# Performance work log

Measured on AMD Instinct MI355X. Metric: run time of the kernel, lower is better.

## Reference

```python
import math
import jax, jax.numpy as jnp
from jax import lax
import numpy as np

D_MODEL = 1024
BATCH = 4
SEQ = 8192
DEPTH = 2

N_MEM = 256
D_HYENA = 256
RW_HEADS = 6
RW_HEAD_DIM = 64
D_RWKV = RW_HEADS * RW_HEAD_DIM
GDN_HEADS = 6
GDN_HEAD_DIM = 64
D_GDN = GDN_HEADS * GDN_HEAD_DIM
D_MIX = D_HYENA + D_RWKV + D_GDN
HY_SHORT = 3
HY_BANDS = 16
HY_EMB = 1 + 2 * HY_BANDS
HY_FFN = 64
HY_FAST_DECAY = 0.3
HY_SLOW_DECAY = 1.5
HY_TARGET = 1e-2
RW_LORA_W = 64
RW_LORA_A = 64
RW_LORA_G = 128
RW_DECAY_SCALE = 0.606531
RW_GN_EPS = 64e-5
GDN_SHORT = 3
GDN_CHUNK = 64
XA_HEADS = 4
XA_HEAD_DIM = D_MODEL // XA_HEADS
D_FF = 2816
NORM_EPS = 1e-6
HY_COLS = 3 * D_HYENA
RW_COLS = 3 * D_RWKV + 2 * RW_LORA_W + 2 * RW_LORA_A + RW_LORA_G
GDN_COLS = 4 * D_GDN + 4 * GDN_HEADS
IN_COLS = HY_COLS + RW_COLS + GDN_COLS


def _split(t, sizes):
    return jnp.split(t, np.cumsum(sizes)[:-1].tolist(), axis=-1)


def rmsnorm(x, g, eps=NORM_EPS):
    xf = x.astype(jnp.float32)
    y = xf * lax.rsqrt(jnp.mean(xf * xf, axis=-1, keepdims=True) + eps)
    return (y * g.astype(jnp.float32)).astype(x.dtype)


def l2norm_heads(t, heads, eps=1e-6):
    B_, L, D = t.shape
    th = t.reshape(B_, L, heads, D // heads)
    th = th * lax.rsqrt(jnp.sum(th * th, axis=-1, keepdims=True) + eps)
    return th.reshape(B_, L, D)


def swiglu(x, w1, w3, w2):
    return (jax.nn.silu(x @ w1) * (x @ w3)) @ w2


def depthwise_conv(u, w):
    K = w.shape[0]
    return lax.conv_general_dilated(u, w[:, None, :].astype(u.dtype), window_strides=(1,),
                                    padding=[(K // 2, K // 2)],
                                    dimension_numbers=("NWC", "WIO", "NWC"),
                                    feature_group_count=u.shape[-1])


def token_shift(u, mu_prev, mu_next):
    prev = jnp.pad(u, ((0, 0), (1, 0), (0, 0)))[:, :-1]
    nxt = jnp.pad(u, ((0, 0), (0, 1), (0, 0)))[:, 1:]
    return u + mu_prev * (prev - u) + mu_next * (nxt - u)


def hyena_positional_features(L):
    t = jnp.linspace(0.0, 1.0, L, dtype=jnp.float32)[:, None]
    ang = 2.0 * math.pi * jnp.arange(L, dtype=jnp.float32)[:, None] / L
    bands = jnp.linspace(1e-4, HY_BANDS - 1, HY_BANDS, dtype=jnp.float32)[None, :]
    z = jnp.concatenate([t, jnp.cos(bands * ang), -jnp.sin(bands * ang)], axis=-1)
    return z, t


def hyena_filter(z, t, freq, w1, b1, w2, b2, w3, decay):
    f32 = jnp.float32
    freq = freq.astype(f32)
    h = jnp.sin(freq * (z @ w1.astype(f32) + b1.astype(f32)))
    h = jnp.sin(freq * (h @ w2.astype(f32) + b2.astype(f32)))
    h = (h @ w3.astype(f32)) * jnp.exp(-t * decay.astype(f32))
    h_fwd, h_bwd = h[:, :D_HYENA], h[:, D_HYENA:]
    kern = jnp.concatenate([h_fwd, jnp.zeros_like(h_fwd[:1]), h_bwd[:0:-1]], axis=0)
    return kern / jnp.sum(jnp.abs(kern), axis=0, keepdims=True)


def two_sided_long_conv(u, kern):
    L = u.shape[1]
    uf = jnp.fft.rfft(u.astype(jnp.float32), n=2 * L, axis=1)
    kf = jnp.fft.rfft(kern, n=2 * L, axis=0)
    return jnp.fft.irfft(uf * kf[None], n=2 * L, axis=1)[:, :L]


def hyena_mixer(p, kern, conv_w, conv_b, bias):
    p = depthwise_conv(p, conv_w) + conv_b
    x0, x1, v = _split(p, (D_HYENA, D_HYENA, D_HYENA))
    u = x1 * v
    y = two_sided_long_conv(u, kern).astype(u.dtype) + bias * u
    return x0 * y


def rwkv7_scan(r, w, k, v, a, b, reverse):
    B_, L, D = r.shape

    def to_heads(t):
        return t.reshape(B_, L, RW_HEADS, RW_HEAD_DIM).transpose(1, 0, 2, 3)

    def step(S, inp):
        r_t, w_t, k_t, v_t, a_t, b_t = inp
        sa = jnp.einsum("bhij,bhj->bhi", S, a_t)
        S = S * w_t[:, :, None, :] + sa[..., None] * b_t[:, :, None, :] + v_t[..., None] * k_t[:, :, None, :]
        return S, jnp.einsum("bhij,bhj->bhi", S, r_t)

    S0 = jnp.zeros((B_, RW_HEADS, RW_HEAD_DIM, RW_HEAD_DIM), jnp.float32)
    _, ys = lax.scan(step, S0, tuple(to_heads(t) for t in (r, w, k, v, a, b)), reverse=reverse)
    return ys.transpose(1, 0, 2, 3).reshape(B_, L, D)


def head_groupnorm(y, w, b, heads, eps):
    B_, L, D = y.shape
    yh = y.reshape(B_, L, heads, D // heads)
    mu = jnp.mean(yh, axis=-1, keepdims=True)
    var = jnp.mean(jnp.square(yh - mu), axis=-1, keepdims=True)
    return ((yh - mu) * lax.rsqrt(var + eps)).reshape(B_, L, D) * w + b


def rwkv7_mixer(p, mu_prev, mu_next, w_lora, w0, a_lora, a0, g_lora, k_k, k_a, r_k, gn_w, gn_b):
    f32 = jnp.float32
    p = token_shift(p, mu_prev, mu_next).astype(f32)
    r, k, v, lw_f, lw_b, la_f, la_b, lg = _split(
        p, (D_RWKV, D_RWKV, D_RWKV, RW_LORA_W, RW_LORA_W, RW_LORA_A, RW_LORA_A, RW_LORA_G))
    gate = jax.nn.sigmoid(lg) @ g_lora.astype(f32)
    kk = l2norm_heads(k * k_k, RW_HEADS)
    y = 0.0
    for d, (lw, la, rev) in enumerate(((lw_f, la_f, False), (lw_b, la_b, True))):
        log_w = -RW_DECAY_SCALE * jax.nn.sigmoid(w0[d] + jnp.tanh(lw) @ w_lora[d].astype(f32))
        a = jax.nn.sigmoid(a0[d] + la @ a_lora[d].astype(f32))
        k_d = k * (1.0 + (a - 1.0) * k_a)
        y = y + rwkv7_scan(r, jnp.exp(log_w), k_d, v, -kk, kk * a, rev)
    y = head_groupnorm(y, gn_w, gn_b, RW_HEADS, RW_GN_EPS)
    B_, L, _ = r.shape
    bonus = jnp.sum((r * k * r_k).reshape(B_, L, RW_HEADS, RW_HEAD_DIM), axis=-1, keepdims=True)
    y = y + (bonus * v.reshape(B_, L, RW_HEADS, RW_HEAD_DIM)).reshape(B_, L, D_RWKV)
    return y * gate


def chunk_gated_delta(q, k, v, g, beta):
    B_, L, H, N = q.shape
    C = GDN_CHUNK
    n = L // C

    def chunks(t):
        return t.reshape(B_, n, C, H, -1).transpose(0, 3, 1, 2, 4)

    def chunks_s(t):
        return t.reshape(B_, n, C, H).transpose(0, 3, 1, 2)

    qc, kc, vc = chunks(q), chunks(k), chunks(v)
    gc = jnp.cumsum(chunks_s(g), axis=-1)
    bc = chunks_s(beta)
    idx = jnp.arange(C)
    causal = idx[:, None] >= idx[None, :]
    decay = jnp.exp(jnp.where(causal, gc[..., :, None] - gc[..., None, :], -jnp.inf))
    kb = kc * bc[..., None]
    lower = jnp.einsum("bhncd,bhnsd->bhncs", kb, kc) * decay
    rhs = jnp.concatenate([vc * bc[..., None], kb * jnp.exp(gc)[..., None]], axis=-1)
    sol = lax.linalg.triangular_solve(lower, rhs, left_side=True, lower=True, unit_diagonal=True)
    u_c, w_c = sol[..., :N], sol[..., N:]
    attn = jnp.einsum("bhncd,bhnsd->bhncs", qc, kc) * decay
    q_dec = qc * jnp.exp(gc)[..., None]
    g_last = gc[..., -1]
    k_end = kc * jnp.exp(g_last[..., None] - gc)[..., None]

    def step(S, inp):
        u_i, w_i, attn_i, q_i, k_i, gl = inp
        v_new = u_i - jnp.einsum("bhcd,bhde->bhce", w_i, S)
        o_i = jnp.einsum("bhcd,bhde->bhce", q_i, S) + jnp.einsum("bhcs,bhse->bhce", attn_i, v_new)
        S = S * jnp.exp(gl)[..., None, None] + jnp.einsum("bhcd,bhce->bhde", k_i, v_new)
        return S, o_i

    xs = tuple(jnp.moveaxis(t, 2, 0) for t in (u_c, w_c, attn, q_dec, k_end, g_last))
    S0 = jnp.zeros((B_, H, N, N), jnp.float32)
    _, o = lax.scan(step, S0, xs)
    return o.transpose(1, 0, 3, 2, 4).reshape(B_, L, H, N)


def gdn_mixer(p, conv_w, a_log, dt_bias, norm_w):
    f32 = jnp.float32
    qkv, zg, a_f, a_b, b_f, b_b = _split(
        p, (3 * D_GDN, D_GDN, GDN_HEADS, GDN_HEADS, GDN_HEADS, GDN_HEADS))
    qkv = jax.nn.silu(depthwise_conv(qkv, conv_w)).astype(f32)
    q, k, v = _split(qkv, (D_GDN, D_GDN, D_GDN))
    B_, L, _ = q.shape
    q = l2norm_heads(q, GDN_HEADS) * (GDN_HEAD_DIM ** -0.5)
    k = l2norm_heads(k, GDN_HEADS)
    hd = lambda t: t.reshape(B_, L, GDN_HEADS, GDN_HEAD_DIM)
    q, k, v = hd(q), hd(k), hd(v)
    o = 0.0
    for d, (ag, bg, rev) in enumerate(((a_f, b_f, False), (a_b, b_b, True))):
        g = -jnp.exp(a_log[d].astype(f32)) * jax.nn.softplus(ag.astype(f32) + dt_bias[d])
        beta = jax.nn.sigmoid(bg.astype(f32))
        if rev:
            o_d = chunk_gated_delta(q[:, ::-1], k[:, ::-1], v[:, ::-1], g[:, ::-1], beta[:, ::-1])[:, ::-1]
        else:
            o_d = chunk_gated_delta(q, k, v, g, beta)
        o = o + o_d
    o = o * lax.rsqrt(jnp.mean(o * o, axis=-1, keepdims=True) + NORM_EPS) * norm_w
    o = o * jax.nn.silu(hd(zg.astype(f32)))
    return o.reshape(B_, L, D_GDN)


def memory_cross_attention(h, mem_n, wq, wk, wv, wo):
    B_, L, _ = h.shape
    M = mem_n.shape[1]
    q = (h @ wq).reshape(B_, L, XA_HEADS, XA_HEAD_DIM)
    k = (mem_n @ wk).reshape(B_, M, XA_HEADS, XA_HEAD_DIM)
    v = (mem_n @ wv).reshape(B_, M, XA_HEADS, XA_HEAD_DIM)
    s = jnp.einsum("blhd,bmhd->bhlm", q, k).astype(jnp.float32) * (XA_HEAD_DIM ** -0.5)
    pr = jax.nn.softmax(s, axis=-1).astype(v.dtype)
    o = jnp.einsum("bhlm,bmhd->blhd", pr, v).reshape(B_, L, D_MODEL)
    return o @ wo


def setup_inputs(seed: int = 0) -> dict:
    key = jax.random.key(seed)
    ks = iter(jax.random.split(key, 96))
    f32 = jnp.float32

    def nrm(shape, scale):
        return scale * jax.random.normal(next(ks), shape, f32)

    def gain(shape):
        return 1.0 + 0.05 * jax.random.normal(next(ks), shape, f32)

    def unif(shape, lo, hi):
# ... rest of the reference not shown
```

## Files before the change

### kernel.hip

```cpp
#include <hip/hip_runtime.h>
#include <hip/hip_bf16.h>
#include <hip/hip_cooperative_groups.h>
#include <cstdio>
namespace cg = cooperative_groups;

typedef unsigned short u16;
using bf16x8 = __attribute__((ext_vector_type(8))) short;
using f32x4 = __attribute__((ext_vector_type(4))) float;

#define DEVI __device__ __forceinline__

constexpr int T_ = 32768, L_ = 8192, NB_ = 4, DM = 1024, DFF = 2816, INC = 3864, INCP = 4096;
constexpr int NTHR = 512, NWV = NTHR / 64;

constexpr size_t OFF_WA = 0;
constexpr size_t OFF_WB = OFF_WA + 11534336;
constexpr size_t OFF_WKV = OFF_WB + 5767168;
constexpr size_t OFF_MEMN = OFF_WKV + 8388608;
constexpr size_t OFF_KM = OFF_MEMN + 2097152;
constexpr size_t OFF_VT = OFF_KM + 4194304;
constexpr size_t OFF_RK = OFF_VT + 4194304;
constexpr size_t OFF_UB = OFF_RK + 16777216;
constexpr size_t OFF_YC = OFF_UB + 20971520;
constexpr size_t OFF_HN = OFF_YC + 16777216;
// ... 167 lines not shown
      for (int m = 0; m < 4; ++m) {
        u16* rowp = O + (size_t)(row0 + ai * HALF + m * 16) * ldc + col0;
#pragma unroll
        for (int bj = 0; bj < 2; ++bj) {
          const f32x4 v0 = acc[ai][bj][m][0], v1 = acc[ai][bj][m][1];
          u32x4 w; w.x = cvt_pk_bf16(v0[0], v0[1]); w.y = cvt_pk_bf16(v0[2], v0[3]); w.z = cvt_pk_bf16(v1[0], v1[1]); w.w = cvt_pk_bf16(v1[2], v1[3]);
          if (col0 + bj * HALF < N) *(u32x4*)(rowp + bj * HALF) = w;
        }
      }
  }
};
struct EpiSwiglu {
  static constexpr bool PERM = false;
  u16* U; int ldu;
  DEVI void operator()(const f32x4 (&acc)[2][2][4][2], const Unit& u, int wr, int wc, int fr, int fq) const {
    const int row0 = u.pm * BM + wr * 64 + fr;
#pragma unroll
    for (int ai = 0; ai < 2; ++ai)
#pragma unroll
      for (int m = 0; m < 4; ++m) {
        u16* rowp = U + (size_t)(row0 + ai * HALF + m * 16) * ldu;
#pragma unroll
        for (int bj = 0; bj < 2; ++bj) {
          const int g32 = (u.pn * BM + bj * HALF + wc * 32) >> 5;
          const f32x4 a = acc[ai][bj][m][0], b = acc[ai][bj][m][1];
          uint2 w;
          w.x = cvt_pk_bf16(siluf(a[0]) * b[0], siluf(a[1]) * b[1]);
          w.y = cvt_pk_bf16(siluf(a[2]) * b[2], siluf(a[3]) * b[3]);
          *(uint2*)(rowp + g32 * 16 + 4 * fq) = w;
        }
      }
  }
};
struct EpiResid {
  static constexpr bool PERM = false;
  float* X; const float* Xin; float scale;
  DEVI void operator()(const f32x4 (&acc)[2][2][4][2], const Unit& u, int wr, int wc, int fr, int fq) const {
    const int row0 = u.pm * BM + wr * 64 + fr, col0 = u.pn * BM + wc * 32 + 4 * fq;
#pragma unroll
    for (int ai = 0; ai < 2; ++ai)
#pragma unroll
      for (int m = 0; m < 4; ++m) {
        const size_t ro = (size_t)(row0 + ai * HALF + m * 16) * DM + col0;
#pragma unroll
        for (int bj = 0; bj < 2; ++bj)
#pragma unroll
          for (int n = 0; n < 2; ++n) {
            const f32x4 xi = *(const f32x4*)(Xin + ro + bj * HALF + n * 16);
            *(f32x4*)(X + ro + bj * HALF + n * 16) = xi + acc[ai][bj][m][n] * scale;
          }
      }
  }
};

template <class Epi>
DEVI void gemm_phase(PG8_LAS unsigned char* lds, const Gemm g, const StaticOrder& S, const Epi& E) {
  const int tid = otid(), wid = __builtin_amdgcn_readfirstlane(tid >> 6), lane = tid & 63, wr = wid >> 2, wc = wid & 3, fr = lane & 15, fq = lane >> 4;
  const int K = g.K, nt = K / BK;
  unsigned voffA[2], voffB[2];
#pragma unroll
  for (int i = 0; i < 2; ++i) { int R, C; stage_rc(tid * 16 + i * 8192, R, C); const int Rb = Epi::PERM ? ((R & ~31) + perm32(R & 31)) : R;
    voffA[i] = (unsigned)(R * K + C) * 2u; voffB[i] = (unsigned)(Rb * K + C) * 2u; }
  const size_t kstep = (size_t)(BK * 2);
  const size_t hstep = (size_t)HALF * K * 2;
  const size_t tstep = 2 * hstep;
  const unsigned ldsw = (unsigned)wid * 1024u;
  const int aoff = lds_byte(wr * 64 + fr, fq * 8), boff = lds_byte(wc * 32 + fr, fq * 8);
#define PG8_SA(b, h) (((b) * 2 + (h)) * HTB)
#define PG8_SB(b, h) ((4 + (b) * 2 + (h)) * HTB)
#define PG8_STAGE(bufoff, gbase, voff) do { _Pragma("unroll") for (int _i = 0; _i < 2; ++_i) \
    __builtin_amdgcn_global_load_lds((const unsigned*)((const char*)(gbase) + (voff)[_i]), (PG8_LAS unsigned*)(lds + (bufoff) + ldsw + _i * 8192), 16, 0, 0); } while (0)
#define PG8_LDA(dst, b, h) do { _Pragma("unroll") for (int m = 0; m < 4; ++m) _Pragma("unroll") for (int k = 0; k < 2; ++k) dst[m][k] = *(const PG8_LAS bf16x8*)(lds + PG8_SA(b, h) + aoff + m * 2048 + k * 1024); } while (0)
#define PG8_LDB(dst, b, h) do { _Pragma("unroll") for (int n = 0; n < 2; ++n) _Pragma("unroll") for (int k = 0; k < 2; ++k) dst[n][k] = *(const PG8_LAS bf16x8*)(lds + PG8_SB(b, h) + boff + n * 2048 + k * 1024); } while (0)
#define PG8_MMA(ai, bj, At, Bt) do { __builtin_amdgcn_s_setprio(1); _Pragma("unroll") for (int m = 0; m < 4; ++m) _Pragma("unroll") for (int n = 0; n < 2; ++n) _Pragma("unroll") for (int k = 0; k < 2; ++k) \
    acc[ai][bj][m][n] = __builtin_amdgcn_mfma_f32_16x16x32_bf16(Bt[n][k], At[m][k], acc[ai][bj][m][n], 0, 0, 0); __builtin_amdgcn_s_setprio(0); } while (0)
#define PG8_WAIT_V(n) asm volatile("s_waitcnt vmcnt(" #n ")" ::: "memory")
#define PG8_WAIT_L(n) asm volatile("s_waitcnt lgkmcnt(" #n ")" ::: "memory")
#define PG8_BAR __builtin_amdgcn_s_barrier()
#define PG8_SCHED __builtin_amdgcn_sched_barrier(0)
  Unit cur, nxt; int ui = 0;
  if (!S.next(0, cur)) return;
  f32x4 acc[2][2][4][2];
#pragma unroll
  for (int a = 0; a < 2; ++a)
#pragma unroll
    for (int b = 0; b < 2; ++b)
#pragma unroll
      for (int m = 0; m < 4; ++m)
#pragma unroll
        for (int n = 0; n < 2; ++n) acc[a][b][m][n] = (f32x4){0.f, 0.f, 0.f, 0.f};
  bf16x8 At[4][2], B0[2][2], B1[2][2];
  const char* cA = (const char*)g.A + (size_t)cur.pm * tstep; const char* cB = (const char*)g.Bt + (size_t)cur.pn * tstep;
  PG8_STAGE(PG8_SB(0, 0), cB, voffB); PG8_STAGE(PG8_SA(0, 0), cA, voffA); PG8_STAGE(PG8_SB(0, 1), cB + hstep, voffB); PG8_STAGE(PG8_SA(0, 1), cA + hstep, voffA);
  if (wr == 1) PG8_BAR;
  PG8_WAIT_V(4); PG8_BAR;
  PG8_STAGE(PG8_SB(1, 0), cB + kstep, voffB); PG8_STAGE(PG8_SA(1, 0), cA + kstep, voffA); PG8_STAGE(PG8_SB(1, 1), cB + hstep + kstep, voffB);
  PG8_WAIT_V(6); PG8_BAR;
  for (;;) {
    const bool has_next = S.next(ui + 1, nxt);
    const char* nA = has_next ? (const char*)g.A + (size_t)nxt.pm * tstep : cA; const char* nB = has_next ? (const char*)g.Bt + (size_t)nxt.pn * tstep : cB;
    for (int t = 0; t < nt; t += 2) {
      const bool last = (t == nt - 2);
      const char* a1 = cA + (size_t)(t + 1) * kstep;
      const char* a2 = last ? nA : cA + (size_t)(t + 2) * kstep; const char* b2 = last ? nB : cB + (size_t)(t + 2) * kstep;
      const char* a3 = a2 + kstep; const char* b3 = b2 + kstep;
      PG8_LDB(B0, 0, 0); PG8_SCHED; PG8_LDA(At, 0, 0); PG8_STAGE(PG8_SA(1, 1), a1 + hstep, voffA);
      PG8_WAIT_L(8); PG8_BAR; PG8_WAIT_L(0); PG8_MMA(0, 0, At, B0); PG8_BAR; PG8_SCHED;
      PG8_LDB(B1, 0, 1); PG8_STAGE(PG8_SB(0, 0), b2, voffB);
      PG8_BAR; PG8_WAIT_L(0); PG8_MMA(0, 1, At, B1); PG8_BAR;
      PG8_LDA(At, 0, 1); PG8_STAGE(PG8_SA(0, 0), a2, voffA);
      PG8_BAR; PG8_WAIT_L(0); PG8_MMA(1, 0, At, B0); PG8_BAR; PG8_SCHED;
      PG8_STAGE(PG8_SB(0, 1), b2 + hstep, voffB);
      PG8_WAIT_V(6); PG8_BAR; PG8_MMA(1, 1, At, B1); PG8_BAR;
      PG8_LDB(B0, 1, 0); PG8_SCHED; PG8_LDA(At, 1, 0); PG8_STAGE(PG8_SA(0, 1), a2 + hstep, voffA);
      PG8_WAIT_L(8); PG8_BAR; PG8_WAIT_L(0); PG8_MMA(0, 0, At, B0); PG8_BAR; PG8_SCHED;
      PG8_LDB(B1, 1, 1); PG8_STAGE(PG8_SB(1, 0), b3, voffB);
      PG8_BAR; PG8_WAIT_L(0); PG8_MMA(0, 1, At, B1); PG8_BAR;
      PG8_LDA(At, 1, 1); PG8_STAGE(PG8_SA(1, 0), a3, voffA);
      PG8_BAR; PG8_WAIT_L(0); PG8_MMA(1, 0, At, B0); PG8_BAR; PG8_SCHED;
      PG8_STAGE(PG8_SB(1, 1), b3 + hstep, voffB);
      PG8_WAIT_V(6); PG8_BAR; PG8_MMA(1, 1, At, B1); PG8_BAR;
    }
    E(acc, cur, wr, wc, fr, fq);
    if (!has_next) break;
#pragma unroll
    for (int a = 0; a < 2; ++a)
#pragma unroll
      for (int b = 0; b < 2; ++b)
#pragma unroll
        for (int m = 0; m < 4; ++m)
#pragma unroll
          for (int n = 0; n < 2; ++n) acc[a][b][m][n] = (f32x4){0.f, 0.f, 0.f, 0.f};
    cur = nxt; cA = nA; cB = nB; ++ui;
  }
  PG8_WAIT_V(0);
  if (wr == 0) PG8_BAR;
  PG8_BAR;
#undef PG8_SA
#undef PG8_SB
#undef PG8_STAGE
#undef PG8_LDA
#undef PG8_LDB
#undef PG8_MMA
#undef PG8_WAIT_V
#undef PG8_WAIT_L
#undef PG8_BAR
#undef PG8_SCHED
}
}

template <class Epi>
DEVI void run_gemm(char* smem, const u16* A, const u16* Bt, int M, int N, int K, const Epi& E, int bid, int b0, int G) {
  pg8::StaticOrder S;
  const int c = (bid >= b0 && bid < b0 + G) ? (bid - b0) : (1 << 28);
  S.init(M, N, G, c);
  pg8::Gemm g{A, Bt, M, N, K};
  pg8::gemm_phase<Epi>((PG8_LAS unsigned char*)smem, g, S, E);
}

DEVI void hyfilter_phase(KP p, char* smem, int bid, int nb) {
  float* z = (float*)smem;
  float* h1 = z + 16 * 33;
  float* h2 = h1 + 16 * 64;
  float* HRAW = (float*)(p->ws + OFF_YRW);
  const int tid = otid();
  for (int it = bid; it < 2 * 512; it += nb) {
    const int l = it >> 9, t0 = (it & 511) * 16;
    const float* freq = p->in[I_HYFREQ] + l * 64;
    const float* w1 = p->in[I_HYW1] + l * 33 * 64;
    const float* b1 = p->in[I_HYB1] + l * 64;
    const float* w2 = p->in[I_HYW2] + l * 64 * 64;
    const float* b2 = p->in[I_HYB2] + l * 64;
    const float* w3 = p->in[I_HYW3] + l * 64 * 512;
    const float* dec = p->in[I_HYDEC] + l * 512;
    for (int e = tid; e < 16 * 33; e += NTHR) {
      int pos = e / 33, f = e % 33;
      int i = t0 + pos;
      float v;
      if (f == 0) {
        v = (float)i / (float)(L_ - 1);
      } else {
        int m = (f - 1) & 15;
        float band = 1e-4f + (float)m * ((15.f - 1e-4f) / 15.f);
        float ang = 6.283185307179586f * (float)i / (float)L_;
        float a = band * ang;
        v = (f <= 16) ? cosf(a) : -sinf(a);
      }
      z[pos * 33 + f] = v;
    }
    __syncthreads();
    {
      const int o = tid & 63;
      const float fo = freq[o], bo = b1[o];
#pragma unroll
      for (int i = 0; i < 16 / NWV; ++i) {
        int pos = (tid >> 6) + NWV * i;
        float s = bo;
#pragma unroll 11
        for (int f = 0; f < 33; ++f) s += z[pos * 33 + f] * w1[f * 64 + o];
        h1[pos * 64 + o] = sinf(fo * s);
      }
    }
    __syncthreads();
    {
      const int o = tid & 63;
      const float fo = freq[o], bo = b2[o];
#pragma unroll
      for (int i = 0; i < 16 / NWV; ++i) {
        int pos = (tid >> 6) + NWV * i;
        float s = bo;
#pragma unroll 16
        for (int f = 0; f < 64; ++f) s += h1[pos * 64 + f] * w2[f * 64 + o];
        h2[pos * 64 + o] = sinf(fo * s);
      }
    }
    __syncthreads();
#pragma unroll 1
    for (int cc = 0; cc < 512 / NTHR; ++cc) {
      const int ch = tid + NTHR * cc;
      float acc[16];
#pragma unroll
      for (int q = 0; q < 16; ++q) acc[q] = 0.f;
#pragma unroll 8
      for (int o = 0; o < 64; ++o) {
        float w = w3[o * 512 + ch];
#pragma unroll
        for (int q = 0; q < 16; ++q) acc[q] += h2[q * 64 + o] * w;
      }
      const float dc = dec[ch];
      float* dst = HRAW + ((size_t)(l * 512 + ch)) * L_ + t0;
#pragma unroll
      for (int q = 0; q < 16; ++q) {
        float tp = (float)(t0 + q) / (float)(L_ - 1);
        dst[q] = acc[q] * __expf(-tp * dc);
      }
    }
    __syncthreads();
  }
}

DEVI void hynorm_phase(KP p, char* smem, int bid, int nb) {
  float* red = (float*)smem;
  const float* HRAW = (const float*)(p->ws + OFF_YRW);
  u16* RK = (u16*)(p->ws + OFF_RK);
  const int tid = otid();
  for (int it = bid; it < 512; it += nb) {
    const int l = it >> 8, c = it & 255;
    const float* hf = HRAW + ((size_t)(l * 512 + c)) * L_;
    const float* hb = HRAW + ((size_t)(l * 512 + 256 + c)) * L_;
    float s = 0.f;
    for (int t = tid; t < L_; t += NTHR) {
      s += fabsf(hf[t]);
      if (t > 0) s += fabsf(hb[t]);
    }
    s = wavesum(s);
    if ((tid & 63) == 0) red[tid >> 6] = s;
    __syncthreads();
    float tot = 0.f;
    for (int w = 0; w < NWV; ++w) tot += red[w];
    const float inv = 1.f / tot;
    u16* dst = RK + (size_t)it * 16384;
    for (int i = tid; i < 16384; i += NTHR) {
      int m = i - 8192;
      float v;
      if (m == -8192) v = 0.f;
      else if (m <= 0) v = hf[-m] * inv;
      else v = hb[m] * inv;
      dst[i] = f2bf(v);
    }
    __syncthreads();
  }
}

DEVI float ldP(const u16* P, int b, int t, int col) {
  return (t >= 0 && t < L_) ? bf2f(P[((size_t)(b * L_ + t)) * INC + col]) : 0.f;
}
DEVI uint4 ldrow8(const u16* P, int b, int t, int col);
DEVI void ld8f(const float* __restrict__ g, float* o);
DEVI void hyprep_phase(KP p, int l, char* smem, int bid, int nb) {
  float* tileU = (float*)smem;
  float* tileX = tileU + 64 * 65;
  const u16* P = (const u16*)(p->ws + OFF_BIG);
  u16* UB = (u16*)(p->ws + OFF_UB);
  u16* X0 = (u16*)(p->ws + OFF_X0);
  const float* cw = p->in[I_HYCW] + l * 3 * 768;
  const float* cb = p->in[I_HYCB] + l * 768;
  const int tid = otid();
  for (int it = bid; it < 2048; it += nb) {
    const int ct = it & 3, tt = (it >> 2) & 127, b = it >> 9;
    const int c0 = ct * 64, t0 = tt * 64;
    {
      const int tl = tid >> 3, cg = tid & 7, t = t0 + tl, c = c0 + cg * 8;
      float xs[3][8];
#pragma unroll
      for (int a3 = 0; a3 < 3; ++a3) {
        float pm[8], p0[8], pp[8], w0[8], w1[8], w2[8], bb[8];
        unpack8(ldrow8(P, b, t - 1, a3 * 256 + c), pm);
        unpack8(ldrow8(P, b, t, a3 * 256 + c), p0);
        unpack8(ldrow8(P, b, t + 1, a3 * 256 + c), pp);
        ld8f(cw + a3 * 256 + c, w0); ld8f(cw + 768 + a3 * 256 + c, w1); ld8f(cw + 1536 + a3 * 256 + c, w2);
        ld8f(cb + a3 * 256 + c, bb);
#pragma unroll
        for (int e = 0; e < 8; ++e) xs[a3][e] = w0[e] * pm[e] + w1[e] * p0[e] + w2[e] * pp[e] + bb[e];
      }
#pragma unroll
      for (int e = 0; e < 8; ++e) {
        tileU[tl * 65 + cg * 8 + e] = xs[1][e] * xs[2][e];
        tileX[tl * 65 + cg * 8 + e] = xs[0][e];
      }
    }
    __syncthreads();
    {
      const int cc = tid >> 3, tq = tid & 7;
      float u8[8], x8[8];
#pragma unroll
      for (int e = 0; e < 8; ++e) { u8[e] = tileU[(tq * 8 + e) * 65 + cc]; x8[e] = tileX[(tq * 8 + e) * 65 + cc]; }
      *(uint4*)(UB + ((size_t)((c0 + cc) * 4 + b)) * UBS + 1024 + t0 + tq * 8) = pack8(u8);
      *(uint4*)(X0 + ((size_t)((c0 + cc) * 4 + b)) * L_ + t0 + tq * 8) = pack8(x8);
    }
    if (tt == 0 || tt == 127) {
      const int poff = (tt == 0) ? 0 : (1024 + L_);
      for (int e = tid; e < 64 * 128; e += NTHR) {
        int cc = e >> 7, q = e & 127;
        *(uint4*)(UB + ((size_t)((c0 + cc) * 4 + b)) * UBS + poff + q * 8) = make_uint4(0, 0, 0, 0);
      }
    }
    __syncthreads();
  }
}

DEVI void hyconv_item(KP p, int l, int item, char* smem) {
  const int tid_ = otid();
  const int lane = tid_ & 63, wv = tid_ >> 6;
  const int fr = lane & 15, fq = lane >> 4;
  const int c = item, it32 = wv;
  const int a = it32 * 32;
  u16* sU = (u16*)smem;
  unsigned* sK = (unsigned*)(smem + 4 * UBS * 2);
  {
    const uint4* gu = (const uint4*)((const u16*)(p->ws + OFF_UB) + (size_t)(c * 4) * UBS);
    const uint4* gk = (const uint4*)((const u16*)(p->ws + OFF_RK) + (size_t)(l * 256 + c) * 16384);
    __syncthreads();
    for (int i = tid_; i < 4 * UBS / 8; i += NTHR) ((uint4*)sU)[i] = gu[i];
    for (int i = tid_; i < 16384 / 8; i += NTHR) ((uint4*)sK)[i] = gk[i];
    __syncthreads();
  }
  f32x4 acc[2][8];
#pragma unroll
  for (int m = 0; m < 2; ++m)
#pragma unroll
    for (int n = 0; n < 8; ++n) acc[m][n] = f32x4{0.f, 0.f, 0.f, 0.f};
#pragma unroll 1
  for (int D = a + 31; D >= a - 255; --D) {
    bf16x8 af[2];
#pragma unroll
    for (int mt = 0; mt < 2; ++mt) {
      int idx = fq * 8 - (mt * 16 + fr) - 32 * D + 8192;
      int bd = idx >> 1;
      unsigned sh = (idx & 1) * 16;
      unsigned d0 = sK[bd], d1 = sK[bd + 1], d2 = sK[bd + 2], d3 = sK[bd + 3], d4 = sK[bd + 4];
      union { unsigned u[4]; bf16x8 v; } cv;
      cv.u[0] = __builtin_amdgcn_alignbit(d1, d0, sh);
      cv.u[1] = __builtin_amdgcn_alignbit(d2, d1, sh);
      cv.u[2] = __builtin_amdgcn_alignbit(d3, d2, sh);
      cv.u[3] = __builtin_amdgcn_alignbit(d4, d3, sh);
      af[mt] = cv.v;
    }
#pragma unroll
    for (int n = 0; n < 8; ++n) {
      const int b = n >> 1, ct = n & 1;
      const int i1 = a + ct * 16 + fr;
      bf16x8 bf = *(const bf16x8*)(sU + b * UBS + 1024 + (i1 - D) * 32 + fq * 8);
      acc[0][n] = __builtin_amdgcn_mfma_f32_16x16x32_bf16(af[0], bf, acc[0][n], 0, 0, 0);
      acc[1][n] = __builtin_amdgcn_mfma_f32_16x16x32_bf16(af[1], bf, acc[1][n], 0, 0, 0);
    }
  }
  const u16* X0 = (const u16*)(p->ws + OFF_X0) + (size_t)(c * 4) * L_;
  u16* Yo = (u16*)(p->ws + OFF_HN);
  const float bias = p->in[I_HYBIAS][l * 256 + c];
#pragma unroll
  for (int n = 0; n < 8; ++n) {
    const int b = n >> 1, ct = n & 1;
    const int i1 = a + ct * 16 + fr;
#pragma unroll
    for (int mt = 0; mt < 2; ++mt) {
      const int t = i1 * 32 + mt * 16 + fq * 4;
      const uint2 xr = *(const uint2*)(X0 + (size_t)b * L_ + t);
      const uint2 ur = *(const uint2*)(sU + b * UBS + 1024 + t);
      const float x0[4] = {bflo(xr.x), bfhi(xr.x), bflo(xr.y), bfhi(xr.y)};
      const float uu[4] = {bflo(ur.x), bfhi(ur.x), bflo(ur.y), bfhi(ur.y)};
#pragma unroll
      for (int j = 0; j < 4; ++j)
        Yo[((size_t)(b * L_ + t + j)) * DM + c] = f2bf(x0[j] * (acc[mt][n][j] + bias * uu[j]));
    }
  }
}

DEVI uint4 ldrow8(const u16* P, int b, int t, int col) {
  if (t < 0 || t >= L_) return make_uint4(0, 0, 0, 0);
  return *(const uint4*)(P + ((size_t)(b * L_ + t)) * INC + col);
}
DEVI void shift8(uint4 pm, uint4 p0, uint4 pp, const float* __restrict__ mup, const float* __restrict__ mun,
// ... 615 lines not shown
#undef ATT_ST
  }
}


#define XB_TMO      128
#define XB_XCNT(j)  (256  + 64 * (j))
#define XB_XSUB(j)  (1280 + 64 * (j))
#define XB_XGEN(j)  (2304 + 64 * (j))
#define XB_TOP      3328
#define XB_TOPGEN   3392
#define XCD_BAR_WORDS 3456
#define XB_SPIN_CAP (1u << 24)
#define LAS __attribute__((address_space(3)))
DEVI unsigned xb_ld(unsigned* p) { return __hip_atomic_load(p, __ATOMIC_RELAXED, __HIP_MEMORY_SCOPE_AGENT); }
DEVI unsigned xb_add(unsigned* p, unsigned v) { return __hip_atomic_fetch_add(p, v, __ATOMIC_RELAXED, __HIP_MEMORY_SCOPE_AGENT); }
DEVI unsigned xb_xcc_id() { return (unsigned)__builtin_amdgcn_s_getreg((3 << 11) | 20) & 0xFu; }
#define XB_SPIN(cond, bar) do { unsigned _sp = 0; while (cond) { __builtin_amdgcn_s_sleep(1); \
    if ((++_sp & 255u) == 0u) { if (xb_ld(&(bar)[XB_TMO])) break; if (_sp > XB_SPIN_CAP) { atomicAdd(&(bar)[XB_TMO], 1u); break; } } } } while (0)
struct XcdBarrier { unsigned* bar; unsigned x; volatile LAS unsigned* st; };
DEVI XcdBarrier xcd_barrier_post(unsigned* bar, volatile LAS unsigned* st) {
  XcdBarrier b; b.bar = bar; b.x = xb_xcc_id(); b.st = st;
  if (threadIdx.x == 0) (void)xb_add(&bar[XB_XCNT(b.x)], 1u);
  return b;
}
DEVI void xcd_barrier_complete(unsigned* bar, unsigned x, unsigned& nloc, unsigned& nx) {
  const unsigned G = gridDim.x * gridDim.y * gridDim.z;
  unsigned sum, cnt, mine, sp = 0u;
  for (;;) {
    sum = 0u; cnt = 0u; mine = 0u;
#pragma unroll
    for (unsigned j = 0; j < 16; ++j) { const unsigned c = xb_ld(&bar[XB_XCNT(j)]); sum += c; cnt += (c > 0u) ? 1u : 0u; mine = (j == x) ? c : mine; }
    if (sum == G) break;
    __builtin_amdgcn_s_sleep(1);
    if ((++sp & 255u) == 0u) { if (xb_ld(&bar[XB_TMO])) break; if (sp > XB_SPIN_CAP) { atomicAdd(&bar[XB_TMO], 1u); break; } }
  }
  nloc = mine > 0u ? mine : 1u; nx = cnt > 0u ? cnt : 1u;
}
DEVI void xcd_barrier(const XcdBarrier& b) {
  asm volatile("s_waitcnt vmcnt(0)" ::: "memory");
  __syncthreads();
  if (threadIdx.x == 0) {
    unsigned* bar = b.bar;
    __builtin_amdgcn_s_waitcnt(0);
    unsigned nloc = b.st[0], nx = b.st[1];
    if (nloc == 0u) { xcd_barrier_complete(bar, b.x, nloc, nx); b.st[0] = nloc; b.st[1] = nx; }
    const unsigned old = xb_add(&bar[XB_XSUB(b.x)], 1u);
    const unsigned gen = old / nloc;
    if (old + 1u == (gen + 1u) * nloc) {
      __builtin_amdgcn_fence(__ATOMIC_RELEASE, "agent");
      asm volatile("s_waitcnt vmcnt(0)" ::: "memory");
      const unsigned og = xb_add(&bar[XB_TOP], 1u);
      const unsigned tg = og / nx;
      if (og + 1u == (tg + 1u) * nx) xb_add(&bar[XB_TOPGEN], 1u);
      else XB_SPIN(xb_ld(&bar[XB_TOPGEN]) == tg, bar);
      __builtin_amdgcn_fence(__ATOMIC_ACQUIRE, "agent");
      xb_add(&bar[XB_XGEN(b.x)], 1u);
      asm volatile("s_waitcnt vmcnt(0)" ::: "memory");
    } else {
      XB_SPIN(xb_ld(&bar[XB_XGEN(b.x)]) == gen, bar);
      __builtin_amdgcn_fence(__ATOMIC_ACQUIRE, "agent");
      asm volatile("s_waitcnt vmcnt(0)" ::: "memory");
    }
  }
  __syncthreads();
}

DEVI void sub_barrier(unsigned* word, unsigned expected) {
  asm volatile("s_waitcnt vmcnt(0)" ::: "memory");
  __syncthreads();
  if (threadIdx.x == 0) {
    __builtin_amdgcn_fence(__ATOMIC_RELEASE, "agent");
    asm volatile("s_waitcnt vmcnt(0)" ::: "memory");
    xb_add(word, 1u);
    unsigned sp = 0;
    while (xb_ld(word) < expected) { __builtin_amdgcn_s_sleep(1); if (++sp > XB_SPIN_CAP) break; }
    __builtin_amdgcn_fence(__ATOMIC_ACQUIRE, "agent");
    asm volatile("s_waitcnt vmcnt(0)" ::: "memory");
  }
  __syncthreads();
}

#ifndef PROBE_RW
#define PROBE_RW 0
#endif
#ifndef PROBE_GD
#define PROBE_GD 0
#endif
#ifndef PROBE_HY
#define PROBE_HY 0
#endif
#ifndef REP_HYPREP
#define REP_HYPREP 1
#endif
#ifndef REP_POST
#define REP_POST 1
#endif
#ifndef REP_ATT
#define REP_ATT 1
#endif
#ifndef REP_NORM
#define REP_NORM 1
#endif
#ifndef REP_P0
#define REP_P0 1
#endif
#ifndef REP_SYNC
#define REP_SYNC 0
#endif
#ifndef REP_MIX
#define REP_MIX 1
#endif
#ifndef REP_G1
#define REP_G1 1
#endif
#ifndef EN_HY
#define EN_HY 1
#endif
#ifndef EN_RW
#define EN_RW 1
#endif
#ifndef EN_GD
#define EN_GD 1
#endif
#ifndef EN_XA
#define EN_XA 1
#endif

__global__ void __launch_bounds__(NTHR, 2) fwd_megakernel(Params p_unused) {
  __shared__ __attribute__((aligned(16))) char smem[SMEM_BYTES];
  const KP kp0 = (KP)__builtin_amdgcn_kernarg_segment_ptr();
#define p (opqk(kp0))
  cg::grid_group grid = cg::this_grid();
  __shared__ uint4 xb_words;
  if (threadIdx.x == 0) xb_words = make_uint4(0u, 0u, 0u, 0u);
  __syncthreads();
  const XcdBarrier xb = xcd_barrier_post((unsigned*)(kp0->ws + OFF_BAR), (volatile LAS unsigned*)&xb_words);
  const int bid = blockIdx.x, nb = gridDim.x;
#define ws (p->ws)
#define WA ((u16*)(ws + OFF_WA))
#define WB ((u16*)(ws + OFF_WB))
#define WKV ((u16*)(ws + OFF_WKV))
#define MEMN ((u16*)(ws + OFF_MEMN))
#define HN ((u16*)(ws + OFF_HN))
#define BIG ((u16*)(ws + OFF_BIG))
#define X (p->out)

  {
  for (int l = 0; l < 2; ++l) {
    convert_phase(p->in[I_WK] + (size_t)l * DM * DM, nullptr, DM, DM, DM, WKV + (size_t)(l * 2 + 0) * DM * DM, smem, bid, nb);
    convert_phase(p->in[I_WV] + (size_t)l * DM * DM, nullptr, DM, DM, DM, WKV + (size_t)(l * 2 + 1) * DM * DM, smem, bid, nb);
  }
  rmsnorm_phase<false>(p->in[I_MEM], p->in[I_MEMNORM], MEMN, 1024, bid, nb);
  hyfilter_phase(p, smem, bid, nb);
  if (gridDim.x == 0x7fffffffu) grid.sync();
  xcd_barrier(xb);
  for (int l = 0; l < 2; ++l) {
    run_gemm(smem, MEMN, WKV + (size_t)(l * 2 + 0) * DM * DM, 1024, 1024, DM,
             pg8::EpiBf16{(u16*)(ws + OFF_KM) + (size_t)l * DM * DM, DM, DM}, bid, (l * 32) % nb, 16);
    run_gemm(smem, WKV + (size_t)(l * 2 + 1) * DM * DM, MEMN, 1024, 1024, DM,
             pg8::EpiBf16{(u16*)(ws + OFF_VT) + (size_t)l * DM * DM, DM, DM}, bid, (l * 32 + 16) % nb, 16);
  }
  hynorm_phase(p, smem, (bid + nb - 64 % nb) % nb, nb);
  xcd_barrier(xb);
  }
  for (int rs_ = 0; rs_ < REP_SYNC; ++rs_) xcd_barrier(xb);

  for (int l = 0; l < 2; ++l) {
    const float* xin = (l == 0) ? p->in[I_X] : X;
    rmsnorm_phase<false>(xin, p->in[I_NFFN1] + l * DM, HN, T_, bid, nb);
    convert_phase(p->in[I_F1W1] + (size_t)l * DM * DFF, p->in[I_F1W3] + (size_t)l * DM * DFF, DM, 2 * DFF, 2 * DFF, WA, smem, bid, nb);
    convert_phase(p->in[I_F1W2] + (size_t)l * DFF * DM, nullptr, DFF, DM, DM, WB, smem, bid, nb);
    xcd_barrier(xb);
    for (int rep_ = 0; rep_ < REP_G1; ++rep_) {
      run_gemm(smem, HN, WA, T_, 2 * DFF, DM, pg8::EpiSwiglu{BIG, DFF}, bid, 0, nb);
      xcd_barrier(xb);
    }
    run_gemm(smem, BIG, WB, T_, DM, DFF, pg8::EpiResid{X, xin, 0.5f}, bid, 0, nb);
    xcd_barrier(xb);
    rmsnorm_phase<false>(X, p->in[I_NMIX] + l * DM, HN, T_, bid, nb);
    convert_phase(p->in[I_WIN] + (size_t)l * DM * INC, nullptr, DM, INC, INCP, WA, smem, bid, nb);
    convert_phase(p->in[I_WOUT] + (size_t)l * DM * DM, nullptr, DM, DM, DM, WB, smem, bid, nb);
    convert_phase(p->in[I_GLORA] + (size_t)l * 128 * 384, nullptr, 128, 384, 384, WKV, smem, (bid + 128) % nb, nb);
    xcd_barrier(xb);
    run_gemm(smem, HN, WA, T_, INCP, DM, pg8::EpiBf16{BIG, INC, INC}, bid, 0, nb);
    xcd_barrier(xb);
    const bool hy_own_prep = (nb == 256);
    if (!hy_own_prep) {
      hyprep_phase(p, l, smem, bid, nb);
      xcd_barrier(xb);
    }
    for (int rep_ = 0; rep_ < REP_MIX; ++rep_) {
      if (rep_ > 0) xcd_barrier(xb);
      const int t5 = otid();
      const int half = t5 >> 8, tl5 = t5 & 255;
      char* hsm = smem + half * SCAN_SMEM;
      for (int r = bid; r < 256; r += nb) {
        if (r < 192) {
          const int q_ = (r < 96) ? r : r - 96;
          const int it_ = (((q_ >> 4) * 8 + (q_ & 7)) << 1) | ((q_ >> 3) & 1);
          if (r < 96) rwscan_pc_item(p, l, it_, smem);
          else gdscan_pc_item(p, l, it_, smem);
        }
        else if (EN_HY) {
          if (hy_own_prep) {
            hyprep_phase(p, l, smem, r - 192, 64);
            sub_barrier((unsigned*)(ws + OFF_BAR) + 3520 + 64 * l, 64u);
          }
          for (int c = r - 192; c < 256; c += 64) hyconv_item(p, l, c, smem);
        }
      }
    }
    xcd_barrier(xb);
    for (int rep_ = 0; rep_ < REP_POST; ++rep_) {
      for (int it = bid; it < 512; it += nb) post_tok_item(p, l, it, smem);
      xcd_barrier(xb);
    }
    run_gemm(smem, HN, WB, T_, DM, DM, pg8::EpiResid{X, X, 1.0f}, bid, 0, nb);
    xcd_barrier(xb);
    for (int rep_ = 0; rep_ < REP_NORM; ++rep_)
    rmsnorm_phase<false>(X, p->in[I_NXA] + l * DM, HN, T_, bid, nb);
    convert_phase(p->in[I_WQ] + (size_t)l * DM * DM, nullptr, DM, DM, DM, WA, smem, bid, nb);
    convert_phase(p->in[I_WO] + (size_t)l * DM * DM, nullptr, DM, DM, DM, WB, smem, bid, nb);
    xcd_barrier(xb);
#if EN_XA
    run_gemm(smem, HN, WA, T_, DM, DM, pg8::EpiBf16{BIG, DM, DM}, bid, 0, nb);
    xcd_barrier(xb);
    for (int rep_ = 0; rep_ < REP_ATT; ++rep_) {
      attn_phase(p, l, smem, bid, nb);
      xcd_barrier(xb);
    }
    run_gemm(smem, HN, WB, T_, DM, DM, pg8::EpiResid{X, X, 1.0f}, bid, 0, nb);
    xcd_barrier(xb);
#endif
    rmsnorm_phase<false>(X, p->in[I_NFFN2] + l * DM, HN, T_, bid, nb);
    convert_phase(p->in[I_F2W1] + (size_t)l * DM * DFF, p->in[I_F2W3] + (size_t)l * DM * DFF, DM, 2 * DFF, 2 * DFF, WA, smem, bid, nb);
    convert_phase(p->in[I_F2W2] + (size_t)l * DFF * DM, nullptr, DFF, DM, DM, WB, smem, bid, nb);
    xcd_barrier(xb);
    for (int rep_ = 0; rep_ < REP_G1; ++rep_) {
      run_gemm(smem, HN, WA, T_, 2 * DFF, DM, pg8::EpiSwiglu{BIG, DFF}, bid, 0, nb);
      xcd_barrier(xb);
    }
    run_gemm(smem, BIG, WB, T_, DM, DFF, pg8::EpiResid{X, X, 0.5f}, bid, 0, nb);
    xcd_barrier(xb);
  }
  rmsnorm_phase<true>(X, p->in[I_NFINAL], X, T_, bid, nb);
#undef p
#undef ws
#undef WA
#undef WB
#undef WKV
#undef MEMN
#undef HN
#undef BIG
#undef X
}

extern "C" void kernel_launch(void* const* d_in, const int* in_sizes, int n_in, void* d_out, int out_size, void* d_ws,
                              size_t ws_size, hipStream_t stream) {
  static int grid_blocks = 0;
  if (!grid_blocks) {
    int dev = 0, cus = 0, per_cu = 0;
    (void)hipGetDevice(&dev);
    (void)hipDeviceGetAttribute(&cus, hipDeviceAttributeMultiprocessorCount, dev);
    (void)hipOccupancyMaxActiveBlocksPerMultiprocessor(&per_cu, fwd_megakernel, NTHR, 0);
    if (per_cu != 1) per_cu = 1;
    grid_blocks = cus * per_cu;
  }
  Params p{};
  for (int i = 0; i < 46; ++i) p.in[i] = (const float*)d_in[i];
  p.out = (float*)d_out;
  p.ws = (char*)d_ws;
  (void)hipMemsetAsync((char*)d_ws + OFF_BAR, 0, 16384, stream);
  void* args[] = {&p};
  hipError_t e = hipLaunchCooperativeKernel((void*)fwd_megakernel, dim3(grid_blocks), dim3(NTHR), args, 0, stream);
  if (e != hipSuccess) fprintf(stderr, "cooperative launch failed: %s (grid %d)\n", hipGetErrorString(e), grid_blocks);
}
```

Baseline: 7.456 ms.

## Move Hyena filter generation and normalization into per-layer mixer side blocks

```diff
diff --git a/kernel.hip b/kernel.hip
--- a/kernel.hip
+++ b/kernel.hip
@@ -343,20 +343,22 @@
 template <class Epi>
 DEVI void run_gemm(char* smem, const u16* A, const u16* Bt, int M, int N, int K, const Epi& E, int bid, int b0, int G) {
   pg8::StaticOrder S;
+  asm volatile("" : "+s"(bid));
   const int c = (bid >= b0 && bid < b0 + G) ? (bid - b0) : (1 << 28);
   S.init(M, N, G, c);
   pg8::Gemm g{A, Bt, M, N, K};
   pg8::gemm_phase<Epi>((PG8_LAS unsigned char*)smem, g, S, E);
 }
 
-DEVI void hyfilter_phase(KP p, char* smem, int bid, int nb) {
+DEVI void hyfilter_phase(KP p, char* smem, int bid, int nb, int l_only = -1, size_t hoff = OFF_YRW) {
   float* z = (float*)smem;
   float* h1 = z + 16 * 33;
   float* h2 = h1 + 16 * 64;
-  float* HRAW = (float*)(p->ws + OFF_YRW);
+  float* HRAW = (float*)(p->ws + hoff);
   const int tid = otid();
-  for (int it = bid; it < 2 * 512; it += nb) {
-    const int l = it >> 9, t0 = (it & 511) * 16;
+  for (int it = bid; it < 512; it += nb) {
+    const int l = l_only, t0 = it * 16;
+    const int slot_ = 0;
     const float* freq = p->in[I_HYFREQ] + l * 64;
     const float* w1 = p->in[I_HYW1] + l * 33 * 64;
     const float* b1 = p->in[I_HYB1] + l * 64;
@@ -419,7 +421,7 @@
         for (int q = 0; q < 16; ++q) acc[q] += h2[q * 64 + o] * w;
       }
       const float dc = dec[ch];
-      float* dst = HRAW + ((size_t)(l * 512 + ch)) * L_ + t0;
+      float* dst = HRAW + ((size_t)(slot_ * 512 + ch)) * L_ + t0;
 #pragma unroll
       for (int q = 0; q < 16; ++q) {
         float tp = (float)(t0 + q) / (float)(L_ - 1);
@@ -430,15 +432,17 @@
   }
 }
 
-DEVI void hynorm_phase(KP p, char* smem, int bid, int nb) {
+DEVI void hynorm_phase(KP p, char* smem, int bid, int nb, int l_only = -1, size_t hoff = OFF_YRW) {
   float* red = (float*)smem;
-  const float* HRAW = (const float*)(p->ws + OFF_YRW);
+  const float* HRAW = (const float*)(p->ws + hoff);
   u16* RK = (u16*)(p->ws + OFF_RK);
   const int tid = otid();
-  for (int it = bid; it < 512; it += nb) {
-    const int l = it >> 8, c = it & 255;
-    const float* hf = HRAW + ((size_t)(l * 512 + c)) * L_;
-    const float* hb = HRAW + ((size_t)(l * 512 + 256 + c)) * L_;
+  for (int it0_ = bid; it0_ < 256; it0_ += nb) {
+    const int l = l_only, c = it0_;
+    const int slot_ = 0;
+    const int it = l * 256 + c;
+    const float* hf = HRAW + ((size_t)(slot_ * 512 + c)) * L_;
+    const float* hb = HRAW + ((size_t)(slot_ * 512 + 256 + c)) * L_;
     float s = 0.f;
     for (int t = tid; t < L_; t += NTHR) {
       s += fabsf(hf[t]);
@@ -1360,7 +1364,6 @@
     convert_phase(p->in[I_WV] + (size_t)l * DM * DM, nullptr, DM, DM, DM, WKV + (size_t)(l * 2 + 1) * DM * DM, smem, bid, nb);
   }
   rmsnorm_phase<false>(p->in[I_MEM], p->in[I_MEMNORM], MEMN, 1024, bid, nb);
-  hyfilter_phase(p, smem, bid, nb);
   if (gridDim.x == 0x7fffffffu) grid.sync();
   xcd_barrier(xb);
   for (int l = 0; l < 2; ++l) {
@@ -1369,33 +1372,33 @@
     run_gemm(smem, WKV + (size_t)(l * 2 + 1) * DM * DM, MEMN, 1024, 1024, DM,
              pg8::EpiBf16{(u16*)(ws + OFF_VT) + (size_t)l * DM * DM, DM, DM}, bid, (l * 32 + 16) % nb, 16);
   }
-  hynorm_phase(p, smem, (bid + nb - 64 % nb) % nb, nb);
   xcd_barrier(xb);
   }
   for (int rs_ = 0; rs_ < REP_SYNC; ++rs_) xcd_barrier(xb);
 
   for (int l = 0; l < 2; ++l) {
+    int bid_l = blockIdx.x; asm volatile("" : "+s"(bid_l));
     const float* xin = (l == 0) ? p->in[I_X] : X;
-    rmsnorm_phase<false>(xin, p->in[I_NFFN1] + l * DM, HN, T_, bid, nb);
-    convert_phase(p->in[I_F1W1] + (size_t)l * DM * DFF, p->in[I_F1W3] + (size_t)l * DM * DFF, DM, 2 * DFF, 2 * DFF, WA, smem, bid, nb);
-    convert_phase(p->in[I_F1W2] + (size_t)l * DFF * DM, nullptr, DFF, DM, DM, WB, smem, bid, nb);
+    rmsnorm_phase<false>(xin, p->in[I_NFFN1] + l * DM, HN, T_, bid_l, nb);
+    convert_phase(p->in[I_F1W1] + (size_t)l * DM * DFF, p->in[I_F1W3] + (size_t)l * DM * DFF, DM, 2 * DFF, 2 * DFF, WA, smem, bid_l, nb);
+    convert_phase(p->in[I_F1W2] + (size_t)l * DFF * DM, nullptr, DFF, DM, DM, WB, smem, bid_l, nb);
     xcd_barrier(xb);
     for (int rep_ = 0; rep_ < REP_G1; ++rep_) {
-      run_gemm(smem, HN, WA, T_, 2 * DFF, DM, pg8::EpiSwiglu{BIG, DFF}, bid, 0, nb);
+      run_gemm(smem, HN, WA, T_, 2 * DFF, DM, pg8::EpiSwiglu{BIG, DFF}, bid_l, 0, nb);
       xcd_barrier(xb);
     }
-    run_gemm(smem, BIG, WB, T_, DM, DFF, pg8::EpiResid{X, xin, 0.5f}, bid, 0, nb);
+    run_gemm(smem, BIG, WB, T_, DM, DFF, pg8::EpiResid{X, xin, 0.5f}, bid_l, 0, nb);
     xcd_barrier(xb);
-    rmsnorm_phase<false>(X, p->in[I_NMIX] + l * DM, HN, T_, bid, nb);
-    convert_phase(p->in[I_WIN] + (size_t)l * DM * INC, nullptr, DM, INC, INCP, WA, smem, bid, nb);
-    convert_phase(p->in[I_WOUT] + (size_t)l * DM * DM, nullptr, DM, DM, DM, WB, smem, bid, nb);
-    convert_phase(p->in[I_GLORA] + (size_t)l * 128 * 384, nullptr, 128, 384, 384, WKV, smem, (bid + 128) % nb, nb);
+    rmsnorm_phase<false>(X, p->in[I_NMIX] + l * DM, HN, T_, bid_l, nb);
+    convert_phase(p->in[I_WIN] + (size_t)l * DM * INC, nullptr, DM, INC, INCP, WA, smem, bid_l, nb);
+    convert_phase(p->in[I_WOUT] + (size_t)l * DM * DM, nullptr, DM, DM, DM, WB, smem, bid_l, nb);
+    convert_phase(p->in[I_GLORA] + (size_t)l * 128 * 384, nullptr, 128, 384, 384, WKV, smem, (bid_l + 128) % nb, nb);
     xcd_barrier(xb);
-    run_gemm(smem, HN, WA, T_, INCP, DM, pg8::EpiBf16{BIG, INC, INC}, bid, 0, nb);
+    run_gemm(smem, HN, WA, T_, INCP, DM, pg8::EpiBf16{BIG, INC, INC}, bid_l, 0, nb);
     xcd_barrier(xb);
-    const bool hy_own_prep = (nb == 256);
+#define hy_own_prep (gridDim.x == 256u)
     if (!hy_own_prep) {
-      hyprep_phase(p, l, smem, bid, nb);
+      hyprep_phase(p, l, smem, bid_l, nb);
       xcd_barrier(xb);
     }
     for (int rep_ = 0; rep_ < REP_MIX; ++rep_) {
@@ -1403,7 +1406,8 @@
       const int t5 = otid();
       const int half = t5 >> 8, tl5 = t5 & 255;
       char* hsm = smem + half * SCAN_SMEM;
-      for (int r = bid; r < 256; r += nb) {
+      int rb_ = bid_l; asm volatile("" : "+s"(rb_));
+      for (int r = rb_; r < 256; r += nb) {
         if (r < 192) {
           const int q_ = (r < 96) ? r : r - 96;
           const int it_ = (((q_ >> 4) * 8 + (q_ & 7)) << 1) | ((q_ >> 3) & 1);
@@ -1412,6 +1416,9 @@
         }
         else if (EN_HY) {
           if (hy_own_prep) {
+            hyfilter_phase(p, smem, r - 192, 64, l, OFF_YC);
+            sub_barrier((unsigned*)(ws + OFF_BAR) + 3648 + 64 * l, 64u);
+            hynorm_phase(p, smem, r - 192, 64, l, OFF_YC);
             hyprep_phase(p, l, smem, r - 192, 64);
             sub_barrier((unsigned*)(ws + OFF_BAR) + 3520 + 64 * l, 64u);
           }
@@ -1421,35 +1428,35 @@
     }
     xcd_barrier(xb);
     for (int rep_ = 0; rep_ < REP_POST; ++rep_) {
-      for (int it = bid; it < 512; it += nb) post_tok_item(p, l, it, smem);
+      for (int it = bid_l; it < 512; it += nb) post_tok_item(p, l, it, smem);
       xcd_barrier(xb);
     }
-    run_gemm(smem, HN, WB, T_, DM, DM, pg8::EpiResid{X, X, 1.0f}, bid, 0, nb);
+    run_gemm(smem, HN, WB, T_, DM, DM, pg8::EpiResid{X, X, 1.0f}, bid_l, 0, nb);
     xcd_barrier(xb);
     for (int rep_ = 0; rep_ < REP_NORM; ++rep_)
-    rmsnorm_phase<false>(X, p->in[I_NXA] + l * DM, HN, T_, bid, nb);
-    convert_phase(p->in[I_WQ] + (size_t)l * DM * DM, nullptr, DM, DM, DM, WA, smem, bid, nb);
-    convert_phase(p->in[I_WO] + (size_t)l * DM * DM, nullptr, DM, DM, DM, WB, smem, bid, nb);
+    rmsnorm_phase<false>(X, p->in[I_NXA] + l * DM, HN, T_, bid_l, nb);
+    convert_phase(p->in[I_WQ] + (size_t)l * DM * DM, nullptr, DM, DM, DM, WA, smem, bid_l, nb);
+    convert_phase(p->in[I_WO] + (size_t)l * DM * DM, nullptr, DM, DM, DM, WB, smem, bid_l, nb);
     xcd_barrier(xb);
 #if EN_XA
-    run_gemm(smem, HN, WA, T_, DM, DM, pg8::EpiBf16{BIG, DM, DM}, bid, 0, nb);
+    run_gemm(smem, HN, WA, T_, DM, DM, pg8::EpiBf16{BIG, DM, DM}, bid_l, 0, nb);
     xcd_barrier(xb);
     for (int rep_ = 0; rep_ < REP_ATT; ++rep_) {
-      attn_phase(p, l, smem, bid, nb);
+      attn_phase(p, l, smem, bid_l, nb);
       xcd_barrier(xb);
     }
-    run_gemm(smem, HN, WB, T_, DM, DM, pg8::EpiResid{X, X, 1.0f}, bid, 0, nb);
+    run_gemm(smem, HN, WB, T_, DM, DM, pg8::EpiResid{X, X, 1.0f}, bid_l, 0, nb);
     xcd_barrier(xb);
 #endif
-    rmsnorm_phase<false>(X, p->in[I_NFFN2] + l * DM, HN, T_, bid, nb);
-    convert_phase(p->in[I_F2W1] + (size_t)l * DM * DFF, p->in[I_F2W3] + (size_t)l * DM * DFF, DM, 2 * DFF, 2 * DFF, WA, smem, bid, nb);
-    convert_phase(p->in[I_F2W2] + (size_t)l * DFF * DM, nullptr, DFF, DM, DM, WB, smem, bid, nb);
+    rmsnorm_phase<false>(X, p->in[I_NFFN2] + l * DM, HN, T_, bid_l, nb);
+    convert_phase(p->in[I_F2W1] + (size_t)l * DM * DFF, p->in[I_F2W3] + (size_t)l * DM * DFF, DM, 2 * DFF, 2 * DFF, WA, smem, bid_l, nb);
+    convert_phase(p->in[I_F2W2] + (size_t)l * DFF * DM, nullptr, DFF, DM, DM, WB, smem, bid_l, nb);
     xcd_barrier(xb);
     for (int rep_ = 0; rep_ < REP_G1; ++rep_) {
-      run_gemm(smem, HN, WA, T_, 2 * DFF, DM, pg8::EpiSwiglu{BIG, DFF}, bid, 0, nb);
+      run_gemm(smem, HN, WA, T_, 2 * DFF, DM, pg8::EpiSwiglu{BIG, DFF}, bid_l, 0, nb);
       xcd_barrier(xb);
     }
-    run_gemm(smem, BIG, WB, T_, DM, DFF, pg8::EpiResid{X, X, 0.5f}, bid, 0, nb);
+    run_gemm(smem, BIG, WB, T_, DM, DFF, pg8::EpiResid{X, X, 0.5f}, bid_l, 0, nb);
     xcd_barrier(xb);
   }
   rmsnorm_phase<true>(X, p->in[I_NFINAL], X, T_, bid, nb);
```

Result: no change. 7.397 ms (-0.8%).
